# Kernel tuning notes

Measured on AMD Instinct MI355X. Metric: run time of the kernel, lower is better.

Reference implementation:

```python
import math
import jax, jax.numpy as jnp
from jax import lax

D_MODEL = 1024
BATCH = 4
SEQ = 8192
DEPTH = 2

HEAD_DIM = 64
ROPE_THETA = 10000.0
NORM_EPS = 1e-6
NEG_INF = -1e30
D_FF = 4 * D_MODEL
Q_BLOCK = 128
MAX_POS_OFFSET = 4096

MLA_HEADS = 8
MLA_Q_RANK = 384
MLA_KV_RANK = 256
MLA_NOPE = 64
MLA_ROPE = 32
MLA_V = 64

DIL_CONFIGS = ((128, 1), (512, 4), (2048, 16))
DIL_GROUPS = len(DIL_CONFIGS)
DIL_HEADS = 4

DIFF_HEADS = 4
DIFF_DIM = 64

MOBA_HEADS = 8
MOBA_BLOCK = 256
MOBA_TOPK = 3
MOBA_Q_CHUNK = 32

N_EVEN = (DEPTH + 1) // 2
N_ODD = DEPTH // 2

EVEN_IN = MLA_Q_RANK + MLA_KV_RANK + MLA_ROPE + 3 * DIL_GROUPS * DIL_HEADS * HEAD_DIM
EVEN_OUT = MLA_HEADS * MLA_V + DIL_HEADS * HEAD_DIM
ODD_IN = 3 * DIFF_HEADS * 2 * DIFF_DIM + 3 * MOBA_HEADS * HEAD_DIM
ODD_OUT = DIFF_HEADS * 2 * DIFF_DIM + MOBA_HEADS * HEAD_DIM


def rms_norm(x, w):
    xf = x.astype(jnp.float32)
    y = xf * lax.rsqrt(jnp.mean(xf * xf, axis=-1, keepdims=True) + NORM_EPS)
    return (y * w.astype(jnp.float32)).astype(x.dtype)


def apply_rope(x, positions):
    half = x.shape[-1] // 2
    inv_freq = ROPE_THETA ** (-jnp.arange(half, dtype=jnp.float32) / half)
    ang = positions.astype(jnp.float32)[:, :, None] * inv_freq
    bshape = ang.shape[:2] + (1,) * (x.ndim - 3) + (half,)
    cos = jnp.cos(ang).reshape(bshape)
    sin = jnp.sin(ang).reshape(bshape)
    xf = x.astype(jnp.float32)
    x1, x2 = xf[..., :half], xf[..., half:]
    return jnp.concatenate([x1 * cos - x2 * sin, x2 * cos + x1 * sin], axis=-1).astype(x.dtype)


def dense_causal_attention(q, k, v):
    b, s, h, dk = q.shape
    nq = s // Q_BLOCK
    scale = dk ** -0.5
    qb = q.reshape(b, nq, Q_BLOCK, h, dk).transpose(1, 0, 2, 3, 4)
    kpos = jnp.arange(s)

    def one_block(args):
        i, qi = args
        sc = jnp.einsum('bqhd,bkhd->bhqk', qi, k, preferred_element_type=jnp.float32) * scale
        qpos = i * Q_BLOCK + jnp.arange(Q_BLOCK)
        sc = jnp.where(qpos[:, None] >= kpos[None, :], sc, NEG_INF)
        p = jax.nn.softmax(sc, axis=-1)
        return jnp.einsum('bhqk,bkhe->bqhe', p.astype(v.dtype), v)

    out = lax.map(one_block, (jnp.arange(nq), qb))
    return out.transpose(1, 0, 2, 3, 4).reshape(b, s, h, v.shape[-1])


def diff_causal_attention(q, k, v, lam):
    b, s, h, _, d = q.shape
    nq = s // Q_BLOCK
    scale = d ** -0.5
    qb = q.reshape(b, nq, Q_BLOCK, h, 2, d).transpose(1, 0, 2, 3, 4, 5)
    kpos = jnp.arange(s)

    def one_block(args):
        i, qi = args
        sc = jnp.einsum('bqhmd,bkhmd->bmhqk', qi, k, preferred_element_type=jnp.float32) * scale
        qpos = i * Q_BLOCK + jnp.arange(Q_BLOCK)
        sc = jnp.where(qpos[:, None] >= kpos[None, :], sc, NEG_INF)
        p = jax.nn.softmax(sc, axis=-1)
        pd = p[:, 0] - lam * p[:, 1]
        return jnp.einsum('bhqk,bkhe->bqhe', pd.astype(v.dtype), v)

    out = lax.map(one_block, (jnp.arange(nq), qb))
    return out.transpose(1, 0, 2, 3, 4).reshape(b, s, h, v.shape[-1])


def sliding_window_lse(q, k, v, window):
    n, l, h, d = q.shape
    blk = window
    lp = -(-l // blk) * blk
    pad = ((0, 0), (0, lp - l), (0, 0), (0, 0))
    q, k, v = jnp.pad(q, pad), jnp.pad(k, pad), jnp.pad(v, pad)
    nb = lp // blk
    qb = q.reshape(n, nb, blk, h, d)
    kb = k.reshape(n, nb, blk, h, d)
    vb = v.reshape(n, nb, blk, h, d)
    prev_pad = ((0, 0), (1, 0), (0, 0), (0, 0), (0, 0))
    kk = jnp.concatenate([jnp.pad(kb[:, :-1], prev_pad), kb], axis=2)
    vv = jnp.concatenate([jnp.pad(vb[:, :-1], prev_pad), vb], axis=2)
    sc = jnp.einsum('nbqhd,nbkhd->nbhqk', qb, kk, preferred_element_type=jnp.float32) * d ** -0.5
    qloc = jnp.arange(blk) + blk
    kloc = jnp.arange(2 * blk)
    rel = qloc[:, None] - kloc[None, :]
    band = (rel >= 0) & (rel <= window)
    kabs = jnp.arange(nb)[:, None, None] * blk + kloc[None, None, :] - blk
    mask = band[None] & (kabs >= 0)
    sc = jnp.where(mask[None, :, None], sc, NEG_INF)
    lse = jax.nn.logsumexp(sc, axis=-1)
    p = jnp.exp(sc - lse[..., None])
    out = jnp.einsum('nbhqk,nbkhd->nbqhd', p.astype(v.dtype), vv).reshape(n, lp, h, d)[:, :l]
    lse = lse.transpose(0, 1, 3, 2).reshape(n, lp, h)[:, :l]
    return out, lse


def dilated_group(q, k, v, window, dilation):
    b, s, h, d = q.shape
    m = s // dilation

    def split(t):
        return t.reshape(b, m, dilation, h, d).transpose(0, 2, 1, 3, 4).reshape(b * dilation, m, h, d)

    out, lse = sliding_window_lse(split(q), split(k), split(v), window // dilation)
    out = out.reshape(b, dilation, m, h, d).transpose(0, 2, 1, 3, 4).reshape(b, s, h, d)
    lse = lse.reshape(b, dilation, m, h).transpose(0, 2, 1, 3).reshape(b, s, h)
    return out, lse


def dilated_mixture(q, k, v):
    outs, lses = [], []
    for g, (w, r) in enumerate(DIL_CONFIGS):
        o, l = dilated_group(q[:, :, g], k[:, :, g], v[:, :, g], w, r)
        outs.append(o)
        lses.append(l)
    alpha = jax.nn.softmax(jnp.stack(lses), axis=0)
    out = jnp.sum(alpha[..., None] * jnp.stack(outs).astype(jnp.float32), axis=0)
    return out.astype(q.dtype)


def moba_attention(q, k, v):
    b, s, h, d = q.shape
    blk = MOBA_BLOCK
    sp = -(-s // blk) * blk
    nb = sp // blk
    scale = d ** -0.5
    pad = ((0, 0), (0, sp - s), (0, 0), (0, 0))
    qp, kp, vp = jnp.pad(q, pad), jnp.pad(k, pad), jnp.pad(v, pad)
    qb = qp.reshape(b, nb, blk, h, d)
    kb = kp.reshape(b, nb, blk, h, d)
    vb = vp.reshape(b, nb, blk, h, d)

    s_own = jnp.einsum('bnqhd,bnkhd->bnhqk', qb, kb, preferred_element_type=jnp.float32) * scale
    s_own = jnp.where(jnp.tril(jnp.ones((blk, blk), dtype=bool)), s_own, NEG_INF)
    lse_own = jax.nn.logsumexp(s_own, axis=-1)
    o_own = jnp.einsum('bnhqk,bnkhd->bnqhd', jnp.exp(s_own - lse_own[..., None]).astype(v.dtype), vb)
    o_own = o_own.reshape(b, sp, h, d)[:, :s].astype(jnp.float32)
    lse_own = lse_own.transpose(0, 1, 3, 2).reshape(b, sp, h)[:, :s]

    kmean = jnp.mean(kb.astype(jnp.float32), axis=2)
    gate = jnp.einsum('bshd,bnhd->bhsn', q.astype(jnp.float32), kmean)
    qblk = jnp.arange(s) // blk
    past = jnp.arange(nb)[None, :] < qblk[:, None]
    gate = jnp.where(past, gate, NEG_INF)
    n_sel = min(MOBA_TOPK, nb)
    _, idx = lax.top_k(gate, n_sel)
    valid = idx < qblk[None, None, :, None]

    kbh = kb.transpose(0, 3, 1, 2, 4)
    vbh = vb.transpose(0, 3, 1, 2, 4)
    nc = s // MOBA_Q_CHUNK
    qc_all = q.transpose(0, 2, 1, 3).reshape(b, h, nc, MOBA_Q_CHUNK, d).transpose(2, 0, 1, 3, 4)
    ic_all = idx.reshape(b, h, nc, MOBA_Q_CHUNK, n_sel).transpose(2, 0, 1, 3, 4)
    vc_all = valid.reshape(b, h, nc, MOBA_Q_CHUNK, n_sel).transpose(2, 0, 1, 3, 4)
    bidx = jnp.arange(b)[:, None, None, None]
    hidx = jnp.arange(h)[None, :, None, None]

    def chunk(args):
        qc, ic, vc = args
        kg = kbh[bidx, hidx, ic]
        vg = vbh[bidx, hidx, ic]
        sc = jnp.einsum('bhqd,bhqjkd->bhqjk', qc, kg, preferred_element_type=jnp.float32) * scale
        sc = jnp.where(vc[..., None], sc, NEG_INF).reshape(b, h, MOBA_Q_CHUNK, n_sel * blk)
        lse = jax.nn.logsumexp(sc, axis=-1)
        p = jnp.exp(sc - lse[..., None]).reshape(b, h, MOBA_Q_CHUNK, n_sel, blk)
        o = jnp.einsum('bhqjk,bhqjkd->bhqd', p.astype(vg.dtype), vg)
        return o, lse

    o_sel, lse_sel = lax.map(chunk, (qc_all, ic_all, vc_all))
    o_sel = o_sel.transpose(1, 0, 3, 2, 4).reshape(b, s, h, d).astype(jnp.float32)
    lse_sel = lse_sel.transpose(1, 0, 3, 2).reshape(b, s, h)

    lse_tot = jnp.logaddexp(lse_own, lse_sel)
    out = (jnp.exp(lse_own - lse_tot)[..., None] * o_own
           + jnp.exp(lse_sel - lse_tot)[..., None] * o_sel)
    return out.astype(q.dtype)


def even_mixer(h, positions, w_in, w_out, q_lat_norm, kv_lat_norm, w_uq, w_ukv,
               mla_qn, mla_kn, dil_qn, dil_kn):
    b, s, _ = h.shape
    u = h @ w_in
    o1 = MLA_Q_RANK
    o2 = o1 + MLA_KV_RANK
    o3 = o2 + MLA_ROPE
    c_q, c_kv, k_r, u_dil = u[..., :o1], u[..., o1:o2], u[..., o2:o3], u[..., o3:]

    q = jnp.einsum('bsr,rhd->bshd', rms_norm(c_q, q_lat_norm), w_uq)
    kv = jnp.einsum('bsr,rhd->bshd', rms_norm(c_kv, kv_lat_norm), w_ukv)
    k_nope, v_a = kv[..., :MLA_NOPE], kv[..., MLA_NOPE:]
    k_rope = jnp.broadcast_to(k_r[:, :, None, :], (b, s, MLA_HEADS, MLA_ROPE))
    k = jnp.concatenate([k_nope, k_rope], axis=-1)
    q, k = rms_norm(q, mla_qn), rms_norm(k, mla_kn)
    q = jnp.concatenate([q[..., :MLA_NOPE], apply_rope(q[..., MLA_NOPE:], positions)], axis=-1)
    k = jnp.concatenate([k[..., :MLA_NOPE], apply_rope(k[..., MLA_NOPE:], positions)], axis=-1)
    o_a = dense_causal_attention(q, k, v_a)

    qkv = u_dil.reshape(b, s, 3, DIL_GROUPS, DIL_HEADS, HEAD_DIM)
    qd = apply_rope(rms_norm(qkv[:, :, 0], dil_qn), positions)
    kd = apply_rope(rms_norm(qkv[:, :, 1], dil_kn), positions)
    o_b = dilated_mixture(qd, kd, qkv[:, :, 2])

    o = jnp.concatenate([o_a.reshape(b, s, -1), o_b.reshape(b, s, -1)], axis=-1)
    return o @ w_out


def odd_mixer(h, positions, w_in, w_out, diff_qn, diff_kn, diff_lambda, diff_subln,
              moba_qn, moba_kn, lam_init):
    b, s, _ = h.shape
    u = h @ w_in
    nqk = DIFF_HEADS * 2 * DIFF_DIM

    qc = u[..., :nqk].reshape(b, s, DIFF_HEADS, 2, DIFF_DIM)
    kc = u[..., nqk:2 * nqk].reshape(b, s, DIFF_HEADS, 2, DIFF_DIM)
    vc = u[..., 2 * nqk:3 * nqk].reshape(b, s, DIFF_HEADS, 2 * DIFF_DIM)
    qc = apply_rope(rms_norm(qc, diff_qn), positions)
    kc = apply_rope(rms_norm(kc, diff_kn), positions)
    lv = diff_lambda.astype(jnp.float32)
    lam = jnp.exp(jnp.sum(lv[0] * lv[1])) - jnp.exp(jnp.sum(lv[2] * lv[3])) + lam_init
    o_c = diff_causal_attention(qc, kc, vc, lam)
    o_c = rms_norm(o_c, diff_subln) * (1.0 - lam_init)

    m = u[..., 3 * nqk:].reshape(b, s, 3, MOBA_HEADS, HEAD_DIM)
    qm = apply_rope(rms_norm(m[:, :, 0], moba_qn), positions)
    km = apply_rope(rms_norm(m[:, :, 1], moba_kn), positions)
    o_d = moba_attention(qm, km, m[:, :, 2])

# ... rest of the reference not shown
```

## Files before the change

### kernel.hip

```cpp
#include <hip/hip_runtime.h>
#include <hip/hip_cooperative_groups.h>
#include <stdint.h>
#include <cstdio>
#include <cmath>
namespace cg = cooperative_groups;

#ifndef MK_COOP
#define MK_COOP 1
#endif

typedef unsigned short bfu;
typedef __attribute__((ext_vector_type(8))) short bf16x8;
typedef __attribute__((ext_vector_type(4))) short s16x4;
typedef short v4i16_t __attribute__((ext_vector_type(4)));
typedef __attribute__((ext_vector_type(16))) float f32x16;
typedef __attribute__((ext_vector_type(4))) float f32x4;
typedef __attribute__((ext_vector_type(2))) float f32x2;
typedef __attribute__((ext_vector_type(4))) unsigned u32x4;
typedef __attribute__((ext_vector_type(2))) unsigned u32x2;
typedef __attribute__((ext_vector_type(2))) __bf16 bf2_t;
typedef __attribute__((address_space(3))) const char* lds_cptr;

#define DI __device__ __forceinline__
#define MFMA(a, b, c) __builtin_amdgcn_mfma_f32_32x32x16_bf16((a), (b), (c), 0, 0, 0)
// ... 139 lines not shown
    }
}

template <int EPI>
DI void gemm_tile(const bfu* __restrict__ A, int lda, const bfu* __restrict__ Bt, int K, int m0, int n0, int N,
                  bfu* Cb, int ldc, const float* resid, float* outf, const float* __restrict__ gate, char* smem) {
    constexpr int STG = 512 * 72;
    bfu* S0 = (bfu*)smem;
    const int tid = threadIdx.x, lane = tid & 63, wid = tid >> 6, l32 = lane & 31, hi = lane >> 5;
    const int wm = wid & 3, wn = wid >> 2;
    f32x16 acc[4][2];
#pragma unroll
    for (int nb = 0; nb < 4; ++nb)
#pragma unroll
        for (int mb = 0; mb < 2; ++mb)
#pragma unroll
            for (int r = 0; r < 16; ++r) acc[nb][mb][r] = 0.f;
    const bfu* Ag = A + (size_t)(m0 + (tid >> 3)) * lda + (tid & 7) * 8;
    const bfu* Bg = Bt + (size_t)(n0 + (tid >> 3)) * K + (tid & 7) * 8;
    u32x4 ra[4], rb[4];
#pragma unroll
    for (int i = 0; i < 4; ++i) { ra[i] = *(const u32x4*)(Ag + (size_t)(64 * i) * lda); rb[i] = *(const u32x4*)(Bg + (size_t)(64 * i) * K); }
    const int nk = K >> 6;
    const int wofs = (tid >> 3) * 72 + (tid & 7) * 8;
    const int arofs = (wm * 64 + l32) * 72 + hi * 8, brofs = 256 * 72 + (wn * 128 + l32) * 72 + hi * 8;
    __syncthreads();
#pragma unroll
    for (int i = 0; i < 4; ++i) { *(u32x4*)(S0 + wofs + 64 * i * 72) = ra[i]; *(u32x4*)(S0 + 256 * 72 + wofs + 64 * i * 72) = rb[i]; }
    if (nk > 1) {
#pragma unroll
        for (int i = 0; i < 4; ++i) { ra[i] = *(const u32x4*)(Ag + (size_t)(64 * i) * lda + 64); rb[i] = *(const u32x4*)(Bg + (size_t)(64 * i) * K + 64); }
    }
    __syncthreads();
    for (int kt = 0; kt < nk; ++kt) {
        const bfu* Sc = S0 + (kt & 1) * STG; bfu* Sn = S0 + ((kt & 1) ^ 1) * STG;
        if (kt + 1 < nk) {
#pragma unroll
            for (int i = 0; i < 4; ++i) { *(u32x4*)(Sn + wofs + 64 * i * 72) = ra[i]; *(u32x4*)(Sn + 256 * 72 + wofs + 64 * i * 72) = rb[i]; }
        }
        if (kt + 2 < nk) {
            const int ko = (kt + 2) * 64;
#pragma unroll
            for (int i = 0; i < 4; ++i) { ra[i] = *(const u32x4*)(Ag + (size_t)(64 * i) * lda + ko); rb[i] = *(const u32x4*)(Bg + (size_t)(64 * i) * K + ko); }
        }
#pragma unroll
        for (int k16 = 0; k16 < 4; ++k16) {
            bf16x8 af[2], bfr[4];
#pragma unroll
            for (int mb = 0; mb < 2; ++mb) af[mb] = *(const bf16x8*)(Sc + arofs + mb * 32 * 72 + k16 * 16);
#pragma unroll
            for (int nb = 0; nb < 4; ++nb) bfr[nb] = *(const bf16x8*)(Sc + brofs + nb * 32 * 72 + k16 * 16);
#pragma unroll
            for (int nb = 0; nb < 4; ++nb)
#pragma unroll
                for (int mb = 0; mb < 2; ++mb) acc[nb][mb] = MFMA(bfr[nb], af[mb], acc[nb][mb]);
        }
        __syncthreads();
    }
#pragma unroll
    for (int nb = 0; nb < 4; ++nb)
#pragma unroll
        for (int mb = 0; mb < 2; ++mb) {
            const int m = m0 + wm * 64 + mb * 32 + l32;
#pragma unroll
            for (int i = 0; i < 4; ++i) {
                const int n = n0 + wn * 128 + nb * 32 + 8 * i + 4 * hi;
                float v0 = acc[nb][mb][4 * i], v1 = acc[nb][mb][4 * i + 1], v2 = acc[nb][mb][4 * i + 2], v3 = acc[nb][mb][4 * i + 3];
                if (n < N) {
                    if (EPI == 2) {
                        const int b = m >> 13;
                        const float4 g = *(const float4*)(gate + b * 6144 + n);
                        const float4 r = *(const float4*)(resid + (size_t)m * 1024 + n);
                        float4 o; o.x = r.x + g.x * v0; o.y = r.y + g.y * v1; o.z = r.z + g.z * v2; o.w = r.w + g.w * v3;
                        *(float4*)(outf + (size_t)m * 1024 + n) = o;
                    } else {
                        if (EPI == 1) { v0 = fmaxf(v0, 0.f); v1 = fmaxf(v1, 0.f); v2 = fmaxf(v2, 0.f); v3 = fmaxf(v3, 0.f); v0 *= v0; v1 *= v1; v2 *= v2; v3 *= v3; }
                        *(u32x2*)(Cb + (size_t)m * ldc + n) = (u32x2){pk2(v0, v1), pk2(v2, v3)};
                    }
                }
            }
        }
}

template <int EPI>
DI void phase_gemm(const bfu* A, int lda, const bfu* Bt, int K, int N, int ntn, bfu* Cb, int ldc, const float* resid, float* outf, const float* gate, char* smem) {
    const int ntiles = 128 * ntn;
    for (int tile = blockIdx.x; tile < ntiles; tile += gridDim.x) {
        const int mt = tile / ntn, nt = tile % ntn;
        gemm_tile<EPI>(A, lda, Bt, K, mt * 256, nt * 256, N, Cb, ldc, resid, outf, gate, smem);
    }
}

DI void headnorm64(bfu* hp, const float* __restrict__ w, const float2* __restrict__ cs, float scale, int j, bool acc_on, f32x4& ka1, f32x4& ka2) {
    const u32x2 a = *(const u32x2*)(hp + 4 * j), b = *(const u32x2*)(hp + 32 + 4 * j);
    float x1[4] = {bflo(a[0]), bfhi(a[0]), bflo(a[1]), bfhi(a[1])}, x2[4] = {bflo(b[0]), bfhi(b[0]), bflo(b[1]), bfhi(b[1])};
    float ss = 0.f;
#pragma unroll
    for (int e = 0; e < 4; ++e) ss += x1[e] * x1[e] + x2[e] * x2[e];
    ss += __shfl_xor(ss, 1); ss += __shfl_xor(ss, 2); ss += __shfl_xor(ss, 4);
    const float r = rsqrtf(ss * (1.f / 64.f) + EPS);
    const float4 w1 = *(const float4*)(w + 4 * j), w2 = *(const float4*)(w + 32 + 4 * j);
    const float wa[4] = {w1.x, w1.y, w1.z, w1.w}, wb[4] = {w2.x, w2.y, w2.z, w2.w};
    float o1[4], o2[4];
#pragma unroll
    for (int e = 0; e < 4; ++e) {
        const float y1 = x1[e] * r * wa[e], y2 = x2[e] * r * wb[e]; const float2 c = cs[4 * j + e];
        o1[e] = y1 * c.x - y2 * c.y; o2[e] = y2 * c.x + y1 * c.y;
    }
    if (acc_on) {
#pragma unroll
        for (int e = 0; e < 4; ++e) { ka1[e] += o1[e]; ka2[e] += o2[e]; }
    }
    *(u32x2*)(hp + 4 * j) = (u32x2){pk2(o1[0] * scale, o1[1] * scale), pk2(o1[2] * scale, o1[3] * scale)};
    *(u32x2*)(hp + 32 + 4 * j) = (u32x2){pk2(o2[0] * scale, o2[1] * scale), pk2(o2[2] * scale, o2[3] * scale)};
}

DI float sq4(u32x2 a) { const float x0 = bflo(a[0]), x1 = bfhi(a[0]), x2 = bflo(a[1]), x3 = bfhi(a[1]); return x0 * x0 + x1 * x1 + x2 * x2 + x3 * x3; }

DI void mla_head(u32x4 nv, unsigned x1, unsigned x2, float rn, float rr, const float* __restrict__ wn, int j, float2 csA, float2 csB, float scale, bfu* dst) {
    float f[8] = {bflo(nv[0]) * rn, bfhi(nv[0]) * rn, bflo(nv[1]) * rn, bfhi(nv[1]) * rn, bflo(nv[2]) * rn, bfhi(nv[2]) * rn, bflo(nv[3]) * rn, bfhi(nv[3]) * rn};
    const float a0 = bflo(x1) * rr, a1 = bfhi(x1) * rr, b0 = bflo(x2) * rr, b1 = bfhi(x2) * rr;
    float ss = a0 * a0 + a1 * a1 + b0 * b0 + b1 * b1;
#pragma unroll
    for (int e = 0; e < 8; ++e) ss += f[e] * f[e];
// ... 204 lines not shown
        const bfu* qr = Qp + (size_t)(rowbase + (long)qstep * rs) * qp + hi * 8;
#pragma unroll
        for (int d0 = 0; d0 < ND0; ++d0) qf[d0] = *(const bf16x8*)(qr + d0 * 16);
    }
    float m = 0.f, l = 0.f; bool started = false;
    f32x16 o[NDV];
#pragma unroll
    for (int dvb = 0; dvb < NDV; ++dvb)
#pragma unroll
        for (int r = 0; r < 16; ++r) o[dvb][r] = 0.f;
    int krow[NKL], kch[NKL], vrow[NVL], vch[NVL];
#pragma unroll
    for (int i = 0; i < NKL; ++i) { const int id = tid + NT * i; krow[i] = id / KCH; kch[i] = id % KCH; }
#pragma unroll
    for (int i = 0; i < NVL; ++i) { const int id = tid + NT * i; vrow[i] = id / VCH; vch[i] = id % VCH; }
    u32x4 rk[NKL], rv[NVL];
#define ATT_LOAD(JJ) do { const int j_ = (JJ); \
    _Pragma("unroll") for (int i = 0; i < NKL; ++i) if (tid + NT * i < 64 * KCH) rk[i] = *(const u32x4*)(Kp + (size_t)(rowbase + (long)(j_ * 64 + krow[i]) * rs) * kp + kch[i] * 8); \
    _Pragma("unroll") for (int i = 0; i < NVL; ++i) rv[i] = *(const u32x4*)(Vp + (size_t)(rowbase + (long)(j_ * 64 + vrow[i]) * rs) * vp + vch[i] * 8); } while (0)
#define ATT_STORE(ST) do { bfu* ks_ = Ks + (ST) * KST; bfu* vs_ = Vs + (ST) * VST; \
    _Pragma("unroll") for (int i = 0; i < NKL; ++i) if (tid + NT * i < 64 * KCH) *(u32x4*)(ks_ + krow[i] * KPT + kch[i] * 8) = rk[i]; \
    _Pragma("unroll") for (int i = 0; i < NVL; ++i) *(u32x4*)(vs_ + (vch[i] >> 2) * 2048 + vrow[i] * 32 + (vch[i] & 3) * 8) = rv[i]; } while (0)
    ATT_LOAD(tlist[0]);
    ATT_STORE(0);
    if (nt > 1) ATT_LOAD(tlist[1]);
    __syncthreads();
    const lds_cptr vb0 = (lds_cptr)Vs + ((lane >> 4) & 1) * 32 + (lane & 3) * 8 + (4 * hi + ((lane & 15) >> 2)) * 64;
    const bfu* ksr0 = Ks + l32 * KPT + hi * 8;
    for (int it = 0; it < nt; ++it) {
        const int cur = it & 1;
        const int jc = tlist[it];
        if (it + 1 < nt) ATT_STORE(cur ^ 1);
        if (it + 2 < nt) ATT_LOAD(tlist[it + 2]);
        bool need;
        if (MODE == 1) need = (jc * 64 <= qw + 31) && (jc * 64 + 63 >= qw - 128);
        else {
            need = (jc * 64 <= qw + 31);
            if (MODE == 2) { const int blk = jc >> 2; if (blk < (q0 >> 8)) need = __any((mysel >> blk) & 1u) != 0; }
        }
        if (need) {
            const bfu* ksr = ksr0 + cur * KST; const lds_cptr vb = vb0 + cur * (VST * 2);
            f32x16 s0, s1;
            const float negm = -m;
#pragma unroll
            for (int r = 0; r < 16; ++r) { s0[r] = negm; s1[r] = negm; }
#pragma unroll
            for (int d0 = 0; d0 < ND0; ++d0) {
                const bf16x8 k0 = *(const bf16x8*)(ksr + d0 * 16), k1 = *(const bf16x8*)(ksr + 32 * KPT + d0 * 16);
                s0 = MFMA(k0, qf[d0], s0); s1 = MFMA(k1, qf[d0], s1);
            }
            const int kbase = jc * 64 + 4 * hi;
            if (MODE == 1) {
#pragma unroll
                for (int r = 0; r < 16; ++r) {
                    const int dd = qstep - (kbase + (r & 3) + 8 * (r >> 2));
                    if (dd < 0 || dd > 128) s0[r] = -INFINITY;
                    if (dd - 32 < 0 || dd - 32 > 128) s1[r] = -INFINITY;
                }
            } else {
                if (jc * 64 + 63 > qw) {
#pragma unroll
                    for (int r = 0; r < 16; ++r) {
                        const int ks = kbase + (r & 3) + 8 * (r >> 2);
                        if (ks > qstep) s0[r] = -INFINITY;
                        if (ks + 32 > qstep) s1[r] = -INFINITY;
                    }
// ... 34 lines not shown
            pf[2] = __builtin_bit_cast(bf16x8, (u32x4){pk2(s1[0], s1[1]), pk2(s1[2], s1[3]), pk2(s1[4], s1[5]), pk2(s1[6], s1[7])});
            pf[3] = __builtin_bit_cast(bf16x8, (u32x4){pk2(s1[8], s1[9]), pk2(s1[10], s1[11]), pk2(s1[12], s1[13]), pk2(s1[14], s1[15])});
#pragma unroll
            for (int sx = 0; sx < 4; ++sx)
#pragma unroll
                for (int dvb = 0; dvb < NDV; ++dvb) {
                    const s16x4 lo = vtr(vb + dvb * 4096 + sx * 1024), hh = vtr(vb + dvb * 4096 + sx * 1024 + 512);
                    const bf16x8 vf = (bf16x8){lo[0], lo[1], lo[2], lo[3], hh[0], hh[1], hh[2], hh[3]};
                    o[dvb] = MFMA(vf, pf[sx], o[dvb]);
                }
        }
        __syncthreads();
    }
#undef ATT_LOAD
#undef ATT_STORE
    l += __shfl_xor(l, 32);
    const float inv = 1.f / l;
    const size_t tok = (size_t)(rowbase + (long)qstep * rs);
#pragma unroll
    for (int dvb = 0; dvb < NDV; ++dvb)
#pragma unroll
        for (int i = 0; i < 4; ++i) {
            const int dv = dvb * 32 + 8 * i + 4 * hi;
            *(u32x2*)(Op + tok * op + dv) = (u32x2){pk2(o[dvb][4 * i] * inv, o[dvb][4 * i + 1] * inv), pk2(o[dvb][4 * i + 2] * inv, o[dvb][4 * i + 3] * inv)};
        }
    if (MODE == 1) { if (hi == 0) lsep[tok * lsest] = m + __builtin_amdgcn_logf(l); }
}

DI void phase_attn_even(const Params& p, char* smem, int* s_item, int rep) {
    char* ws = p.ws;
    const bfu* ubuf = (const bfu*)(ws + OFF_UBUF);
    const bfu* Qa = (const bfu*)p.out; const bfu* Ka = Qa + (size_t)T * 768; const bfu* Va = Ka + (size_t)T * 768;
    bfu* obuf = (bfu*)(ws + OFF_OBUF); bfu* dil_o = (bfu*)(ws + OFF_HBUF); float* dil_lse = (float*)(ws + OFF_HBUF + 48 * MiB);
    int* ctr = (int*)(ws + OFF_CTR) + 2 * rep;
    const int total = 1024 + 1536;
    while (true) {
        __syncthreads();
        if (threadIdx.x == 0) *s_item = atomicAdd(ctr, 1);
        __syncthreads();
        const int i = *s_item;
        if (i >= total) break;
        if (i < 1024) {
            const int qt = 31 - (i >> 5), bh = i & 31, b = bh >> 3, h = bh & 7;
            attn_item<96, 64, 0>(Qa + h * 96, 768, Ka + h * 96, 768, Va + h * 64, 512, (long)b * SEQ, 1, qt * 256, obuf + h * 64, 768, nullptr, 0, nullptr, smem);
        } else {
            const int i2 = i - 1024, g = i2 >> 9, r2 = i2 & 511, h = r2 & 3, b = (r2 >> 2) & 3, qi = r2 >> 4;
            const int rr = (g == 0) ? 1 : (g == 1 ? 4 : 16), tpc = 32 / rr, cls = qi / tpc, st = qi % tpc;
            const int gh = g * 4 + h;
            attn_item<64, 64, 1>(ubuf + 672 + gh * 64, 3072, ubuf + 672 + 768 + gh * 64, 3072, ubuf + 672 + 1536 + gh * 64, 3072, (long)b * SEQ + cls, rr, st * 256,
                                 dil_o + gh * 64, 768, dil_lse + gh, 12, nullptr, smem);
        }
    }
}
DI void phase_attn_odd(const Params& p, char* smem, int* s_item, int rep) {
    char* ws = p.ws;
    const bfu* ubuf = (const bfu*)(ws + OFF_UBUF);
    bfu* obuf = (bfu*)(ws + OFF_OBUF); bfu* dbuf = (bfu*)(ws + OFF_DBUF); const float* kpart = (const float*)(ws + OFF_KPART);
    int* ctr = (int*)(ws + OFF_CTR) + 1 + 2 * rep;
    const int total = 2048;
    while (true) {
        __syncthreads();
        if (threadIdx.x == 0) *s_item = atomicAdd(ctr, 1);
        __syncthreads();
        const int i = *s_item;
        if (i >= total) break;
        const int qt = 31 - (i >> 6), kind = (i >> 5) & 1, bh = i & 31, b = bh >> 3, hh = bh & 7;
        if (kind == 0) {
            attn_item<64, 128, 0>(ubuf + hh * 64, 3072, ubuf + 512 + hh * 64, 3072, ubuf + 1024 + (hh >> 1) * 128, 3072, (long)b * SEQ, 1, qt * 256,
                                  dbuf + hh * 128, 1024, nullptr, 0, nullptr, smem);
        } else {
            attn_item<64, 64, 2>(ubuf + 1536 + hh * 64, 3072, ubuf + 2048 + hh * 64, 3072, ubuf + 2560 + hh * 64, 3072, (long)b * SEQ, 1, qt * 256,
                                 obuf + 512 + hh * 64, 1024, nullptr, 0, kpart + (size_t)b * (32 * 4 * 512) + hh * 64, smem);
        }
    }
}

#define XB_TMO      128
#define XB_XCNT(j)  (256  + 64 * (j))
#define XB_XSUB(j)  (1280 + 64 * (j))
#define XB_XGEN(j)  (2304 + 64 * (j))
#define XB_TOP      3328
#define XB_TOPGEN   3392
#define XCD_BAR_WORDS 3456
#define XB_SPIN_CAP (1u << 18)
#define LAS __attribute__((address_space(3)))

__device__ __forceinline__ unsigned xb_ld(unsigned* p)              { return __hip_atomic_load(p, __ATOMIC_RELAXED, __HIP_MEMORY_SCOPE_AGENT); }
__device__ __forceinline__ unsigned xb_add(unsigned* p, unsigned v) { return __hip_atomic_fetch_add(p, v, __ATOMIC_RELAXED, __HIP_MEMORY_SCOPE_AGENT); }
__device__ __forceinline__ unsigned xb_xcc_id() { return (unsigned)__builtin_amdgcn_s_getreg((3 << 11) | 20) & 0xFu; }
#define XB_SPIN(cond, bar) do { unsigned _sp = 0; while (cond) { __builtin_amdgcn_s_sleep(1); \
    if ((++_sp & 255u) == 0u) { if (xb_ld(&(bar)[XB_TMO])) break; if (_sp > XB_SPIN_CAP) { atomicAdd(&(bar)[XB_TMO], 1u); break; } } } } while (0)

struct XcdBarrier {
    unsigned* bar; unsigned x;
    volatile LAS unsigned* st;
};

__device__ __forceinline__ XcdBarrier xcd_barrier_post(unsigned* bar, volatile LAS unsigned* st) {
    XcdBarrier b; b.bar = bar; b.x = xb_xcc_id(); b.st = st;
// ... 33 lines not shown
            else XB_SPIN(xb_ld(&bar[XB_TOPGEN]) == tg, bar);
            __builtin_amdgcn_fence(__ATOMIC_ACQUIRE, "agent");
            xb_add(&bar[XB_XGEN(b.x)], 1u);
            asm volatile("s_waitcnt vmcnt(0)" ::: "memory");
        } else {
            XB_SPIN(xb_ld(&bar[XB_XGEN(b.x)]) == gen, bar);
            __builtin_amdgcn_fence(__ATOMIC_ACQUIRE, "agent");
            asm volatile("s_waitcnt vmcnt(0)" ::: "memory");
        }
    }
    __syncthreads();
}

#ifndef MK_REPMASK
#define MK_REPMASK 0u
#endif
#define PHASE_BEGIN(k) if (p.phase_lo <= (k) && (k) < p.phase_hi) { for (int rep_ = 0; rep_ < (((MK_REPMASK >> (k)) & 1u) ? 2 : 1); ++rep_) {
#define PHASE_MID(k) if (rep_ == 0 && ((MK_REPMASK >> (k)) & 1u)) xcd_barrier(xb); }
#define PHASE_END(k) PHASE_MID(k) if (p.coop && (k) + 1 < p.phase_hi) xcd_barrier(xb); }
__global__ void __launch_bounds__(512) mega(Params p) {
    extern __shared__ __attribute__((aligned(16))) char smem[];
    __shared__ int s_item;
    __shared__ uint4 xb_words;
    char* ws = p.ws;
    if (threadIdx.x == 0) xb_words = make_uint4(0u, 0u, 0u, 0u);
    __syncthreads();
    XcdBarrier xb = xcd_barrier_post((unsigned*)(ws + OFF_CTR + 4096), (volatile LAS unsigned*)&xb_words);
    bfu* hbuf = (bfu*)(ws + OFF_HBUF); bfu* obuf = (bfu*)(ws + OFF_OBUF); bfu* ubuf = (bfu*)(ws + OFF_UBUF); bfu* hid = ubuf;
    const float* mod0 = (const float*)(ws + OFF_MOD); const float* mod1 = mod0 + 4 * 6144;
    PHASE_BEGIN(0) phase_prep(p, smem); PHASE_END(0)
    PHASE_BEGIN(1) phase_modfin(p); PHASE_END(1)
    PHASE_BEGIN(2) phase_normmod(p.x, p.norm_mix, mod0, 0, hbuf); PHASE_END(2)
    PHASE_BEGIN(3) phase_gemm<0>(hbuf, 1024, (const bfu*)(ws + OFF_WIN0), 1024, 2976, 12, ubuf, 3072, nullptr, nullptr, nullptr, smem); PHASE_END(3)
    PHASE_BEGIN(4)
            for (int tile = blockIdx.x; tile < 128 * 7; tile += gridDim.x) {
                const int mt = tile / 7, nt = tile % 7;
                if (nt < 3) gemm_tile<0>(ubuf, 3072, (const bfu*)(ws + OFF_WUQ), 384, mt * 256, nt * 256, 768, hbuf, 768, nullptr, nullptr, nullptr, smem);
                else gemm_tile<0>(ubuf + 384, 3072, (const bfu*)(ws + OFF_WUKV), 256, mt * 256, (nt - 3) * 256, 1024, obuf, 1024, nullptr, nullptr, nullptr, smem);
            }
    PHASE_END(4)
    PHASE_BEGIN(5) phase_post_even(p); PHASE_END(5)
    PHASE_BEGIN(6) phase_attn_even(p, smem, &s_item, rep_); PHASE_END(6)
    PHASE_BEGIN(7) phase_dil_merge(p); PHASE_END(7)
    PHASE_BEGIN(8) phase_gemm<2>(obuf, 768, (const bfu*)(ws + OFF_WOUT0), 768, 1024, 4, nullptr, 0, p.x, p.out, mod0 + 2048, smem); PHASE_END(8)
    PHASE_BEGIN(9) phase_normmod(p.out, p.norm_mlp, mod0, 3072, hbuf); PHASE_END(9)
    PHASE_BEGIN(10) phase_gemm<1>(hbuf, 1024, (const bfu*)(ws + OFF_W1_0), 1024, 4096, 16, hid, 4096, nullptr, nullptr, nullptr, smem); PHASE_END(10)
    PHASE_BEGIN(11) phase_gemm<2>(hid, 4096, (const bfu*)(ws + OFF_W2_0), 4096, 1024, 4, nullptr, 0, p.out, p.out, mod0 + 5120, smem); PHASE_END(11)
    PHASE_BEGIN(12) phase_normmod(p.out, p.norm_mix + 1024, mod1, 0, hbuf); PHASE_END(12)
    PHASE_BEGIN(13) phase_gemm<0>(hbuf, 1024, (const bfu*)(ws + OFF_WIN1), 1024, 3072, 12, ubuf, 3072, nullptr, nullptr, nullptr, smem); PHASE_END(13)
    PHASE_BEGIN(14) phase_post_odd(p, smem); PHASE_END(14)
    PHASE_BEGIN(15) phase_attn_odd(p, smem, &s_item, rep_); PHASE_END(15)
    PHASE_BEGIN(16) phase_diff_combine(p); PHASE_END(16)
    PHASE_BEGIN(17) phase_gemm<2>(obuf, 1024, (const bfu*)(ws + OFF_WOUT1), 1024, 1024, 4, nullptr, 0, p.out, p.out, mod1 + 2048, smem); PHASE_END(17)
    PHASE_BEGIN(18) phase_normmod(p.out, p.norm_mlp + 1024, mod1, 3072, hbuf); PHASE_END(18)
    PHASE_BEGIN(19) phase_gemm<1>(hbuf, 1024, (const bfu*)(ws + OFF_W1_1), 1024, 4096, 16, hid, 4096, nullptr, nullptr, nullptr, smem); PHASE_END(19)
    PHASE_BEGIN(20) phase_gemm<2>(hid, 4096, (const bfu*)(ws + OFF_W2_1), 4096, 1024, 4, nullptr, 0, p.out, p.out, mod1 + 5120, smem); PHASE_END(20)
    if (p.coop == 2) cg::this_grid().sync();
}

extern "C" void kernel_launch(void* const* d_in, const int* in_sizes, int n_in, void* d_out, int out_size, void* d_ws, size_t ws_size, hipStream_t stream) {
    static int grid_blocks = 0;
    if (!grid_blocks) {
        int dev = 0, cus = 0, per_cu = 0;
        (void)hipGetDevice(&dev);
        (void)hipDeviceGetAttribute(&cus, hipDeviceAttributeMultiprocessorCount, dev);
        (void)hipFuncSetAttribute((const void*)mega, hipFuncAttributeMaxDynamicSharedMemorySize, DYN_LDS);
        (void)hipOccupancyMaxActiveBlocksPerMultiprocessor(&per_cu, mega, NT, DYN_LDS);
        if (per_cu != 1) per_cu = 1;
        grid_blocks = cus * per_cu;
    }
    if (ws_size < WS_END) fprintf(stderr, "workspace too small: %zu < %zu\n", ws_size, (size_t)WS_END);
    Params p{};
// ... 24 lines not shown
```

Baseline: 4.567 ms.

## Stage GEMM epilogue through LDS, XCD-aware tile mapping, static attention scheduling

Several changes at once. The GEMM main loop gets sched_barriers and unroll 1. The epilogue is staged through LDS so global stores are coalesced 16-byte row writes. Tiles are mapped per XCD (blockIdx & 7) when the grid is 256 blocks, so blocks sharing an L2 reuse A and B panels. The atomic work-queue scheduling in both attention phases is replaced by a static XCD-aware assignment, and phase 4 is split into two phase_gemm calls. This adds extra LDS round trips and __syncthreads in the epilogue. The static attention assignment may load-balance worse than the dynamic queue under causal imbalance. A compile-time probe path is also added.

```diff
diff --git a/kernel.hip b/kernel.hip
--- a/kernel.hip
+++ b/kernel.hip
@@ -195,17 +195,20 @@
         for (int i = 0; i < 4; ++i) { ra[i] = *(const u32x4*)(Ag + (size_t)(64 * i) * lda + 64); rb[i] = *(const u32x4*)(Bg + (size_t)(64 * i) * K + 64); }
     }
     __syncthreads();
+#pragma unroll 1
     for (int kt = 0; kt < nk; ++kt) {
         const bfu* Sc = S0 + (kt & 1) * STG; bfu* Sn = S0 + ((kt & 1) ^ 1) * STG;
         if (kt + 1 < nk) {
 #pragma unroll
             for (int i = 0; i < 4; ++i) { *(u32x4*)(Sn + wofs + 64 * i * 72) = ra[i]; *(u32x4*)(Sn + 256 * 72 + wofs + 64 * i * 72) = rb[i]; }
         }
+        __builtin_amdgcn_sched_barrier(0);
         if (kt + 2 < nk) {
             const int ko = (kt + 2) * 64;
 #pragma unroll
             for (int i = 0; i < 4; ++i) { ra[i] = *(const u32x4*)(Ag + (size_t)(64 * i) * lda + ko); rb[i] = *(const u32x4*)(Bg + (size_t)(64 * i) * K + ko); }
         }
+        __builtin_amdgcn_sched_barrier(0);
 #pragma unroll
         for (int k16 = 0; k16 < 4; ++k16) {
             bf16x8 af[2], bfr[4];
@@ -220,39 +223,171 @@
         }
         __syncthreads();
     }
-#pragma unroll
-    for (int nb = 0; nb < 4; ++nb)
-#pragma unroll
-        for (int mb = 0; mb < 2; ++mb) {
-            const int m = m0 + wm * 64 + mb * 32 + l32;
-#pragma unroll
-            for (int i = 0; i < 4; ++i) {
-                const int n = n0 + wn * 128 + nb * 32 + 8 * i + 4 * hi;
-                float v0 = acc[nb][mb][4 * i], v1 = acc[nb][mb][4 * i + 1], v2 = acc[nb][mb][4 * i + 2], v3 = acc[nb][mb][4 * i + 3];
-                if (n < N) {
-                    if (EPI == 2) {
-                        const int b = m >> 13;
-                        const float4 g = *(const float4*)(gate + b * 6144 + n);
-                        const float4 r = *(const float4*)(resid + (size_t)m * 1024 + n);
-                        float4 o; o.x = r.x + g.x * v0; o.y = r.y + g.y * v1; o.z = r.z + g.z * v2; o.w = r.w + g.w * v3;
-                        *(float4*)(outf + (size_t)m * 1024 + n) = o;
-                    } else {
-                        if (EPI == 1) { v0 = fmaxf(v0, 0.f); v1 = fmaxf(v1, 0.f); v2 = fmaxf(v2, 0.f); v3 = fmaxf(v3, 0.f); v0 *= v0; v1 *= v1; v2 *= v2; v3 *= v3; }
-                        *(u32x2*)(Cb + (size_t)m * ldc + n) = (u32x2){pk2(v0, v1), pk2(v2, v3)};
+    if (EPI != 2) {
+        constexpr int CP = 264;
+        bfu* Cs = (bfu*)smem;
+#pragma unroll
+        for (int nb = 0; nb < 4; ++nb)
+#pragma unroll
+            for (int mb = 0; mb < 2; ++mb) {
+                const int row = wm * 64 + mb * 32 + l32;
+#pragma unroll
+                for (int i = 0; i < 4; ++i) {
+                    const int col = wn * 128 + nb * 32 + 8 * i + 4 * hi;
+                    float v0 = acc[nb][mb][4 * i], v1 = acc[nb][mb][4 * i + 1], v2 = acc[nb][mb][4 * i + 2], v3 = acc[nb][mb][4 * i + 3];
+                    if (EPI == 1) { v0 = fmaxf(v0, 0.f); v1 = fmaxf(v1, 0.f); v2 = fmaxf(v2, 0.f); v3 = fmaxf(v3, 0.f); v0 *= v0; v1 *= v1; v2 *= v2; v3 *= v3; }
+                    *(u32x2*)(Cs + row * CP + col) = (u32x2){pk2(v0, v1), pk2(v2, v3)};
+                }
+            }
+        __syncthreads();
+        const int c8 = (tid & 31) * 8, n = n0 + c8;
+#pragma unroll 1
+        for (int ps = 0; ps < 16; ++ps) {
+            const int row = ps * 16 + (tid >> 5);
+            const u32x4 v = *(const u32x4*)(Cs + row * CP + c8);
+            if (n < N) *(u32x4*)(Cb + (size_t)(m0 + row) * ldc + n) = v;
+        }
+        __syncthreads();
+    } else {
+        constexpr int CPF = 132;
+        float* Cs = (float*)smem;
+#pragma unroll
+        for (int p2 = 0; p2 < 2; ++p2) {
+#pragma unroll
+            for (int nbl = 0; nbl < 2; ++nbl)
+#pragma unroll
+                for (int mb = 0; mb < 2; ++mb) {
+                    const int row = wm * 64 + mb * 32 + l32;
+#pragma unroll
+                    for (int i = 0; i < 4; ++i) {
+                        const int col = wn * 64 + nbl * 32 + 8 * i + 4 * hi;
+                        *(f32x4*)(Cs + row * CPF + col) = (f32x4){acc[2 * p2 + nbl][mb][4 * i], acc[2 * p2 + nbl][mb][4 * i + 1], acc[2 * p2 + nbl][mb][4 * i + 2], acc[2 * p2 + nbl][mb][4 * i + 3]};
                     }
                 }
+            __syncthreads();
+            const int cl = (tid & 31) * 4;
+            const int n = n0 + (cl >> 6) * 128 + (2 * p2 + ((cl >> 5) & 1)) * 32 + (cl & 31);
+#pragma unroll 1
+            for (int ps = 0; ps < 16; ++ps) {
+                const int row = ps * 16 + (tid >> 5), m = m0 + row, b = m >> 13;
+                const f32x4 v = *(const f32x4*)(Cs + row * CPF + cl);
+                const float4 g = *(const float4*)(gate + b * 6144 + n);
+                const float4 r = *(const float4*)(resid + (size_t)m * 1024 + n);
+                float4 o; o.x = r.x + g.x * v[0]; o.y = r.y + g.y * v[1]; o.z = r.z + g.z * v[2]; o.w = r.w + g.w * v[3];
+                *(float4*)(outf + (size_t)m * 1024 + n) = o;
             }
-        }
-}
-
+            __syncthreads();
+        }
+    }
+}
+
+DI bool gemm_map(int round, int nsn, int nwt, int& mt, int& nt) {
+    const int x = blockIdx.x & 7, li = blockIdx.x >> 3;
+    const int st = round * 8 + x;
+    if (st >= 16 * nsn || (li >> 3) >= nwt) return false;
+    const int sm = st / nsn, sn = st % nsn;
+    mt = sm * 8 + (li & 7); nt = sn * nwt + (li >> 3);
+    return true;
+}
 template <int EPI>
 DI void phase_gemm(const bfu* A, int lda, const bfu* Bt, int K, int N, int ntn, bfu* Cb, int ldc, const float* resid, float* outf, const float* gate, char* smem) {
-    const int ntiles = 128 * ntn;
-    for (int tile = blockIdx.x; tile < ntiles; tile += gridDim.x) {
-        const int mt = tile / ntn, nt = tile % ntn;
-        gemm_tile<EPI>(A, lda, Bt, K, mt * 256, nt * 256, N, Cb, ldc, resid, outf, gate, smem);
-    }
-}
+    const bool xcd = (gridDim.x == 256);
+    const int nwt = (ntn % 4 == 0) ? 4 : ntn, nsn = ntn / nwt;
+    const int rounds = xcd ? 2 * nsn : (128 * ntn + (int)gridDim.x - 1) / (int)gridDim.x;
+    for (int r = 0; r < rounds; ++r) {
+        int mt = 0, nt = 0; bool ok;
+        if (xcd) ok = gemm_map(r, nsn, nwt, mt, nt);
+        else { const int tile = r * gridDim.x + blockIdx.x; ok = tile < 128 * ntn; mt = tile / ntn; nt = tile % ntn; }
+        if (ok) gemm_tile<EPI>(A, lda, Bt, K, mt * 256, nt * 256, N, Cb, ldc, resid, outf, gate, smem);
+    }
+}
+
+
+#ifndef MK_PROBE
+#define MK_PROBE 0
+#endif
+#if MK_PROBE
+template <int VAR>
+DI void gemm_probe(const bfu* __restrict__ A, int lda, const bfu* __restrict__ Bt, int K, int m0, int n0, float* sinkp, int sink, char* smem) {
+    constexpr int STG = 512 * 72;
+    bfu* S0 = (bfu*)smem;
+    const int tid = threadIdx.x, lane = tid & 63, wid = tid >> 6, l32 = lane & 31, hi = lane >> 5;
+    const int wm = wid & 3, wn = wid >> 2;
+    f32x16 acc[4][2];
+#pragma unroll
+    for (int nb = 0; nb < 4; ++nb)
+#pragma unroll
+        for (int mb = 0; mb < 2; ++mb)
+#pragma unroll
+            for (int r = 0; r < 16; ++r) acc[nb][mb][r] = 0.f;
+    const bfu* Ag = A + (size_t)(m0 + (tid >> 3)) * lda + (tid & 7) * 8;
+    const bfu* Bg = Bt + (size_t)(n0 + (tid >> 3)) * K + (tid & 7) * 8;
+    u32x4 ra[4], rb[4];
+#pragma unroll
+    for (int i = 0; i < 4; ++i) { ra[i] = *(const u32x4*)(Ag + (size_t)(64 * i) * lda); rb[i] = *(const u32x4*)(Bg + (size_t)(64 * i) * K); }
+    const int nk = K >> 6;
+    const int wofs = (tid >> 3) * 72 + (tid & 7) * 8;
+    const int arofs = (wm * 64 + l32) * 72 + hi * 8, brofs = 256 * 72 + (wn * 128 + l32) * 72 + hi * 8;
+    __syncthreads();
+#pragma unroll
+    for (int i = 0; i < 4; ++i) { *(u32x4*)(S0 + wofs + 64 * i * 72) = ra[i]; *(u32x4*)(S0 + 256 * 72 + wofs + 64 * i * 72) = rb[i]; }
+    __syncthreads();
+#pragma unroll 1
+    for (int kt = 0; kt < nk; ++kt) {
+        const bfu* Sc = S0 + (kt & 1) * STG; bfu* Sn = S0 + ((kt & 1) ^ 1) * STG;
+        if (VAR != 2 && kt + 1 < nk) {
+#pragma unroll
+            for (int i = 0; i < 4; ++i) { *(u32x4*)(Sn + wofs + 64 * i * 72) = ra[i]; *(u32x4*)(Sn + 256 * 72 + wofs + 64 * i * 72) = rb[i]; }
+        }
+        __builtin_amdgcn_sched_barrier(0);
+        if (VAR != 1 && VAR != 2 && kt + 2 < nk) {
+            const int ko = (kt + 2) * 64;
+#pragma unroll
+            for (int i = 0; i < 4; ++i) { ra[i] = *(const u32x4*)(Ag + (size_t)(64 * i) * lda + ko); rb[i] = *(const u32x4*)(Bg + (size_t)(64 * i) * K + ko); }
+        }
+        __builtin_amdgcn_sched_barrier(0);
+        if (VAR == 3) {
+            bf16x8 af[2], bfr[4];
+#pragma unroll
+            for (int mb = 0; mb < 2; ++mb) af[mb] = *(const bf16x8*)(Sc + arofs + mb * 32 * 72);
+#pragma unroll
+            for (int nb = 0; nb < 4; ++nb) bfr[nb] = *(const bf16x8*)(Sc + brofs + nb * 32 * 72);
+#pragma unroll
+            for (int k16 = 0; k16 < 4; ++k16)
+#pragma unroll
+                for (int nb = 0; nb < 4; ++nb)
+#pragma unroll
+                    for (int mb = 0; mb < 2; ++mb) acc[nb][mb] = MFMA(bfr[nb], af[mb], acc[nb][mb]);
+        } else {
+#pragma unroll
+            for (int k16 = 0; k16 < 4; ++k16) {
+                bf16x8 af[2], bfr[4];
+#pragma unroll
+                for (int mb = 0; mb < 2; ++mb) af[mb] = *(const bf16x8*)(Sc + arofs + mb * 32 * 72 + k16 * 16);
+#pragma unroll
+                for (int nb = 0; nb < 4; ++nb) bfr[nb] = *(const bf16x8*)(Sc + brofs + nb * 32 * 72 + k16 * 16);
+#pragma unroll
+                for (int nb = 0; nb < 4; ++nb)
+#pragma unroll
+                    for (int mb = 0; mb < 2; ++mb) acc[nb][mb] = MFMA(bfr[nb], af[mb], acc[nb][mb]);
+            }
+        }
+        __syncthreads();
+    }
+    if (sink) {
+#pragma unroll
+        for (int nb = 0; nb < 4; ++nb)
+#pragma unroll
+            for (int mb = 0; mb < 2; ++mb)
+#pragma unroll
+                for (int r = 0; r < 16; ++r) sinkp[tid * 128 + (nb * 2 + mb) * 16 + r] = acc[nb][mb][r];
+    }
+}
+template <int VAR>
+DI void phase_gemm_probe(const bfu* A, const bfu* Bt, float* sinkp, int sink, char* smem) {
+    for (int r = 0; r < 6; ++r) { int mt, nt; if (gemm_map(r, 3, 4, mt, nt)) gemm_probe<VAR>(A, 1024, Bt, 1024, mt * 256, nt * 256, sinkp, sink, smem); }
+}
+#endif
 
 DI void headnorm64(bfu* hp, const float* __restrict__ w, const float2* __restrict__ cs, float scale, int j, bool acc_on, f32x4& ka1, f32x4& ka2) {
     const u32x2 a = *(const u32x2*)(hp + 4 * j), b = *(const u32x2*)(hp + 32 + 4 * j);
@@ -523,6 +658,7 @@
         const int jc = tlist[it];
         if (it + 1 < nt) ATT_STORE(cur ^ 1);
         if (it + 2 < nt) ATT_LOAD(tlist[it + 2]);
+        __builtin_amdgcn_sched_barrier(0);
         bool need;
         if (MODE == 1) need = (jc * 64 <= qw + 31) && (jc * 64 + 63 >= qw - 128);
         else {
@@ -623,39 +759,35 @@
     const bfu* ubuf = (const bfu*)(ws + OFF_UBUF);
     const bfu* Qa = (const bfu*)p.out; const bfu* Ka = Qa + (size_t)T * 768; const bfu* Va = Ka + (size_t)T * 768;
     bfu* obuf = (bfu*)(ws + OFF_OBUF); bfu* dil_o = (bfu*)(ws + OFF_HBUF); float* dil_lse = (float*)(ws + OFF_HBUF + 48 * MiB);
-    int* ctr = (int*)(ws + OFF_CTR) + 2 * rep;
-    const int total = 1024 + 1536;
-    while (true) {
-        __syncthreads();
-        if (threadIdx.x == 0) *s_item = atomicAdd(ctr, 1);
-        __syncthreads();
-        const int i = *s_item;
-        if (i >= total) break;
-        if (i < 1024) {
-            const int qt = 31 - (i >> 5), bh = i & 31, b = bh >> 3, h = bh & 7;
-            attn_item<96, 64, 0>(Qa + h * 96, 768, Ka + h * 96, 768, Va + h * 64, 512, (long)b * SEQ, 1, qt * 256, obuf + h * 64, 768, nullptr, 0, nullptr, smem);
-        } else {
-            const int i2 = i - 1024, g = i2 >> 9, r2 = i2 & 511, h = r2 & 3, b = (r2 >> 2) & 3, qi = r2 >> 4;
-            const int rr = (g == 0) ? 1 : (g == 1 ? 4 : 16), tpc = 32 / rr, cls = qi / tpc, st = qi % tpc;
-            const int gh = g * 4 + h;
-            attn_item<64, 64, 1>(ubuf + 672 + gh * 64, 3072, ubuf + 672 + 768 + gh * 64, 3072, ubuf + 672 + 1536 + gh * 64, 3072, (long)b * SEQ + cls, rr, st * 256,
-                                 dil_o + gh * 64, 768, dil_lse + gh, 12, nullptr, smem);
-        }
+    const int nblk = gridDim.x;
+    for (int it = blockIdx.x; it < 1024; it += nblk) {
+        int bh, qt;
+        if (nblk == 256) { const int x = blockIdx.x & 7, li = blockIdx.x >> 3, hs = it >> 8; bh = x + 8 * hs; qt = (hs & 1) ? li : 31 - li; }
+        else { bh = it & 31; qt = 31 - (it >> 5); }
+        const int b = bh >> 3, h = bh & 7;
+        __syncthreads();
+        attn_item<96, 64, 0>(Qa + h * 96, 768, Ka + h * 96, 768, Va + h * 64, 512, (long)b * SEQ, 1, qt * 256, obuf + h * 64, 768, nullptr, 0, nullptr, smem);
+    }
+    for (int i2 = blockIdx.x; i2 < 1536; i2 += nblk) {
+        const int g = i2 >> 9, r2 = i2 & 511, h = r2 & 3, b = (r2 >> 2) & 3, qi = r2 >> 4;
+        const int rr = (g == 0) ? 1 : (g == 1 ? 4 : 16), tpc = 32 / rr, cls = qi / tpc, st = qi % tpc;
+        const int gh = g * 4 + h;
+        __syncthreads();
+        attn_item<64, 64, 1>(ubuf + 672 + gh * 64, 3072, ubuf + 672 + 768 + gh * 64, 3072, ubuf + 672 + 1536 + gh * 64, 3072, (long)b * SEQ + cls, rr, st * 256,
+                             dil_o + gh * 64, 768, dil_lse + gh, 12, nullptr, smem);
     }
 }
 DI void phase_attn_odd(const Params& p, char* smem, int* s_item, int rep) {
     char* ws = p.ws;
     const bfu* ubuf = (const bfu*)(ws + OFF_UBUF);
     bfu* obuf = (bfu*)(ws + OFF_OBUF); bfu* dbuf = (bfu*)(ws + OFF_DBUF); const float* kpart = (const float*)(ws + OFF_KPART);
-    int* ctr = (int*)(ws + OFF_CTR) + 1 + 2 * rep;
-    const int total = 2048;
-    while (true) {
-        __syncthreads();
-        if (threadIdx.x == 0) *s_item = atomicAdd(ctr, 1);
-        __syncthreads();
-        const int i = *s_item;
-        if (i >= total) break;
-        const int qt = 31 - (i >> 6), kind = (i >> 5) & 1, bh = i & 31, b = bh >> 3, hh = bh & 7;
+    const int nblk = gridDim.x;
+    for (int it = blockIdx.x; it < 2048; it += nblk) {
+        int bh, qt, kind;
+        if (nblk == 256) { const int x = blockIdx.x & 7, li = blockIdx.x >> 3, hs = it >> 8; kind = hs >> 2; bh = x + 8 * (hs & 3); qt = (hs & 1) ? li : 31 - li; }
+        else { kind = (it >> 5) & 1; bh = it & 31; qt = 31 - (it >> 6); }
+        const int b = bh >> 3, hh = bh & 7;
+        __syncthreads();
         if (kind == 0) {
             attn_item<64, 128, 0>(ubuf + hh * 64, 3072, ubuf + 512 + hh * 64, 3072, ubuf + 1024 + (hh >> 1) * 128, 3072, (long)b * SEQ, 1, qt * 256,
                                   dbuf + hh * 128, 1024, nullptr, 0, nullptr, smem);
@@ -755,12 +887,12 @@
     PHASE_BEGIN(1) phase_modfin(p); PHASE_END(1)
     PHASE_BEGIN(2) phase_normmod(p.x, p.norm_mix, mod0, 0, hbuf); PHASE_END(2)
     PHASE_BEGIN(3) phase_gemm<0>(hbuf, 1024, (const bfu*)(ws + OFF_WIN0), 1024, 2976, 12, ubuf, 3072, nullptr, nullptr, nullptr, smem); PHASE_END(3)
+#if MK_PROBE
+    if (p.coop) { phase_gemm_probe<MK_PROBE - 1>(hbuf, (const bfu*)(ws + OFF_WIN0), (float*)(ws + OFF_DBUF), p.pad_, smem); xcd_barrier(xb); }
+#endif
     PHASE_BEGIN(4)
-            for (int tile = blockIdx.x; tile < 128 * 7; tile += gridDim.x) {
-                const int mt = tile / 7, nt = tile % 7;
-                if (nt < 3) gemm_tile<0>(ubuf, 3072, (const bfu*)(ws + OFF_WUQ), 384, mt * 256, nt * 256, 768, hbuf, 768, nullptr, nullptr, nullptr, smem);
-                else gemm_tile<0>(ubuf + 384, 3072, (const bfu*)(ws + OFF_WUKV), 256, mt * 256, (nt - 3) * 256, 1024, obuf, 1024, nullptr, nullptr, nullptr, smem);
-            }
+            phase_gemm<0>(ubuf, 3072, (const bfu*)(ws + OFF_WUQ), 384, 768, 3, hbuf, 768, nullptr, nullptr, nullptr, smem);
+            phase_gemm<0>(ubuf + 384, 3072, (const bfu*)(ws + OFF_WUKV), 256, 1024, 4, obuf, 1024, nullptr, nullptr, nullptr, smem);
     PHASE_END(4)
     PHASE_BEGIN(5) phase_post_even(p); PHASE_END(5)
     PHASE_BEGIN(6) phase_attn_even(p, smem, &s_item, rep_); PHASE_END(6)
```

After: 4.415 ms. 1.03x faster.
